# Optimization experiments

Measured on AMD Instinct MI355X. Metric: run time of the kernel, lower is better.

The kernel has to match this reference:

```python
"""Hybrid decoder layer (Hymba-style parallel head groups) with sandwich RMSNorm.

Per layer:
  h = RMSNorm_pre(x); one combined input projection h @ w_in whose columns are
  partitioned between two head groups:
    group A (GLA): 4 heads, q/k 64-dim, v 128-dim, low-rank (rank 16) data-dependent
      key-wise forget gate alpha = sigmoid(.)^(1/16), chunked causal linear attention
      (chunk 64, state carried across chunks), per-head RMSNorm and swish output gate.
    group B (SWA): 8 query heads / 2 kv heads of dim 64, causal sliding window 128,
      partial rotary (first 16 of 64 dims, theta 5e5), learned per-head attention sink,
      computed over banded 128-query blocks (current + previous key block).
  concat(group outputs) @ w_out -> RMSNorm_post -> residual add.
  Gated MLP: RMSNorm_pre -> up-projection (value|gate) -> causal depthwise conv
  (width 3) over positions -> gelu(gate) * value -> down-projection -> RMSNorm_post
  -> residual add.

Inputs: x (BATCH, SEQ, D_MODEL) float32, positions (BATCH, SEQ) int32, per-layer
parameters stacked along a leading DEPTH axis. Output: (BATCH, SEQ, D_MODEL).
"""
import jax, jax.numpy as jnp
from jax import lax
import numpy as np

D_MODEL = 1024
BATCH = 8
SEQ = 8192
DEPTH = 1

GLA_HEADS = 4
GLA_DK = 64
GLA_DV = 128
GLA_GATE_RANK = 16
GLA_TAU = 16.0
GLA_CHUNK = 64
SWA_HEADS = 8
SWA_KV_HEADS = 2
SWA_HD = 64
SWA_WINDOW = 128
SWA_BLOCK = 128
ROPE_THETA = 500000.0
ROPE_DIM = SWA_HD // 4
D_FF = 2816
CONV_WIDTH = 3
EPS = 1e-6
MAX_POS_OFFSET = 4096

GLA_QK = GLA_HEADS * GLA_DK
GLA_V = GLA_HEADS * GLA_DV
SWA_Q = SWA_HEADS * SWA_HD
SWA_KV = SWA_KV_HEADS * SWA_HD
MIX_WIDTH = GLA_V + SWA_Q
IN_SPLITS = (GLA_QK, GLA_QK, GLA_V, GLA_GATE_RANK, GLA_V, SWA_Q, SWA_KV, SWA_KV)
IN_WIDTH = GLA_QK * 2 + GLA_V * 2 + GLA_GATE_RANK + SWA_Q + SWA_KV * 2


def rmsnorm(x, w):
    xf = x.astype(jnp.float32)
    y = xf * lax.rsqrt(jnp.mean(xf * xf, axis=-1, keepdims=True) + EPS)
    return (y * w.astype(jnp.float32)).astype(x.dtype)


def partial_rotary(x, positions):
    half = ROPE_DIM // 2
    inv_freq = ROPE_THETA ** (-jnp.arange(half, dtype=jnp.float32) * (2.0 / ROPE_DIM))
    ang = positions.astype(jnp.float32)[..., None] * inv_freq
    cos = jnp.cos(ang)[:, :, None, :]
    sin = jnp.sin(ang)[:, :, None, :]
    xr = x[..., :ROPE_DIM].astype(jnp.float32)
    x1, x2 = xr[..., :half], xr[..., half:]
    rot = jnp.concatenate([x1 * cos - x2 * sin, x2 * cos + x1 * sin], axis=-1)
    return jnp.concatenate([rot.astype(x.dtype), x[..., ROPE_DIM:]], axis=-1)


def gla_chunked(q, k, v, log_a):
    """Causal GLA: S_t = diag(a_t) S_{t-1} + k_t^T v_t, o_t = q_t S_t.
    q, k, log_a: (B, T, H, dk); v: (B, T, H, dv). Returns (B, T, H, dv)."""
    B, T, H, dk = q.shape
    dv = v.shape[-1]
    C = GLA_CHUNK
    n = T // C

    def to_chunks(t):
        return t.reshape(B, n, C, H, t.shape[-1]).transpose(1, 0, 3, 2, 4).astype(jnp.float32)

    qc = to_chunks(q * (dk ** -0.5))
    kc, vc, gc = to_chunks(k), to_chunks(v), to_chunks(log_a)
    causal = jnp.tril(jnp.ones((C, C), dtype=bool))[:, :, None]

    def step(S, inp):
        qi, ki, vi, gi = inp
        b = jnp.cumsum(gi, axis=2)
        o_inter = jnp.einsum('bhcd,bhde->bhce', qi * jnp.exp(b), S)
        diff = b[:, :, :, None, :] - b[:, :, None, :, :]
        decay = jnp.exp(jnp.where(causal, diff, -jnp.inf))
        A = jnp.einsum('bhid,bhjd,bhijd->bhij', qi, ki, decay)
        o_intra = jnp.einsum('bhij,bhje->bhie', A, vi)
        b_last = b[:, :, -1:, :]
        S_new = jnp.exp(b_last[:, :, 0, :])[..., None] * S + jnp.einsum(
            'bhcd,bhce->bhde', ki * jnp.exp(b_last - b), vi)
        return S_new, o_inter + o_intra

    S0 = jnp.zeros((B, H, dk, dv), jnp.float32)
    _, o = lax.scan(step, S0, (qc, kc, vc, gc))
    return o.transpose(1, 0, 3, 2, 4).reshape(B, T, H, dv).astype(v.dtype)


def swa_sink_attention(q, k, v, sinks):
    """Causal sliding-window GQA with per-head sink logit, banded 128-query blocks.
    q: (B, T, Hq, hd); k, v: (B, T, Hkv, hd); sinks: (Hq,). Returns (B, T, Hq*hd)."""
    B, T, Hq, hd = q.shape
    Hkv = k.shape[2]
    G = Hq // Hkv
    W = SWA_BLOCK
    n = T // W
    qb = q.reshape(B, n, W, Hkv, G, hd).astype(jnp.float32)

    def with_prev(t):
        tb = t.reshape(B, n, W, Hkv, hd).astype(jnp.float32)
        prev = jnp.pad(tb, ((0, 0), (1, 0), (0, 0), (0, 0), (0, 0)))[:, :-1]
        return jnp.concatenate([prev, tb], axis=2)

    kb, vb = with_prev(k), with_prev(v)
    s = jnp.einsum('bnqhgd,bnshd->bhgnqs', qb, kb) * (hd ** -0.5)
    blk = jnp.arange(n)[:, None, None]
    qpos = blk * W + jnp.arange(W)[None, :, None]
    kpos = (blk - 1) * W + jnp.arange(2 * W)[None, None, :]
    mask = (kpos <= qpos) & (kpos > qpos - SWA_WINDOW) & (kpos >= 0)
    s = jnp.where(mask, s, -jnp.inf)
    sink = sinks.astype(jnp.float32).reshape(Hkv, G)[None, :, :, None, None]
    m = jnp.maximum(s.max(axis=-1), sink)
    p = jnp.exp(s - m[..., None])
    denom = p.sum(axis=-1) + jnp.exp(sink - m)
    o = jnp.einsum('bhgnqs,bnshd->bnqhgd', p, vb) / denom.transpose(0, 3, 4, 1, 2)[..., None]
    return o.reshape(B, T, Hq * hd).astype(q.dtype)


def causal_depthwise_conv(h, w, b):
    T = h.shape[1]
    hp = jnp.pad(h, ((0, 0), (CONV_WIDTH - 1, 0), (0, 0)))
    out = b
    for j in range(CONV_WIDTH):
        out = out + w[j] * hp[:, j:j + T]
    return out


def setup_inputs(seed: int = 0) -> dict:
    key = jax.random.key(seed)
    ks = jax.random.split(key, 18)
    nrm = jax.random.normal
    f32 = jnp.float32
    x = nrm(ks[0], (BATCH, SEQ, D_MODEL), f32)
    offs = jax.random.randint(ks[1], (BATCH, 1), 0, MAX_POS_OFFSET, dtype=jnp.int32)
    positions = (offs + jnp.arange(SEQ, dtype=jnp.int32)[None, :]).astype(jnp.int32)
    gain = lambda k_, d: 1.0 + 0.05 * nrm(k_, (DEPTH, d), f32)
    return {
        "x": x,
        "positions": positions,
        "pre_mix_norm": gain(ks[2], D_MODEL),
        "w_in": nrm(ks[3], (DEPTH, D_MODEL, IN_WIDTH), f32) * D_MODEL ** -0.5,
        "gla_gate_up": nrm(ks[4], (DEPTH, GLA_GATE_RANK, GLA_QK), f32) * GLA_GATE_RANK ** -0.5,
        "gla_gate_bias": 0.1 * nrm(ks[5], (DEPTH, GLA_QK), f32),
        "gla_out_norm": gain(ks[6], GLA_DV),
        "swa_sinks": nrm(ks[7], (DEPTH, SWA_HEADS), f32),
        "w_out": nrm(ks[8], (DEPTH, MIX_WIDTH, D_MODEL), f32) * MIX_WIDTH ** -0.5,
        "post_mix_norm": gain(ks[9], D_MODEL),
        "pre_ffn_norm": gain(ks[10], D_MODEL),
        "w_up": nrm(ks[11], (DEPTH, D_MODEL, 2 * D_FF), f32) * D_MODEL ** -0.5,
        "conv_w": nrm(ks[12], (DEPTH, CONV_WIDTH, 2 * D_FF), f32) * CONV_WIDTH ** -0.5,
        "conv_b": 0.02 * nrm(ks[13], (DEPTH, 2 * D_FF), f32),
        "w_down": nrm(ks[14], (DEPTH, D_FF, D_MODEL), f32) * D_FF ** -0.5,
        "post_ffn_norm": gain(ks[15], D_MODEL),
    }


def reference(x, positions, pre_mix_norm, w_in, gla_gate_up, gla_gate_bias, gla_out_norm,
              swa_sinks, w_out, post_mix_norm, pre_ffn_norm, w_up, conv_w, conv_b, w_down,
              post_ffn_norm):
    B, T, _ = x.shape
    split_points = np.cumsum(IN_SPLITS)[:-1].tolist()
    for l in range(DEPTH):
        h = rmsnorm(x, pre_mix_norm[l])
        proj = h @ w_in[l]
        gq, gk, gv, glr, gg, sq, sk, sv = jnp.split(proj, split_points, axis=-1)

        gate_logits = (glr @ gla_gate_up[l] + gla_gate_bias[l]).astype(jnp.float32)
        log_a = (jax.nn.log_sigmoid(gate_logits) / GLA_TAU).reshape(B, T, GLA_HEADS, GLA_DK)
        o_gla = gla_chunked(gq.reshape(B, T, GLA_HEADS, GLA_DK),
                            gk.reshape(B, T, GLA_HEADS, GLA_DK),
                            gv.reshape(B, T, GLA_HEADS, GLA_DV), log_a)
        o_gla = rmsnorm(o_gla, gla_out_norm[l]) * jax.nn.silu(gg.reshape(B, T, GLA_HEADS, GLA_DV))
        o_gla = o_gla.reshape(B, T, GLA_V)

        q = partial_rotary(sq.reshape(B, T, SWA_HEADS, SWA_HD), positions)
        k = partial_rotary(sk.reshape(B, T, SWA_KV_HEADS, SWA_HD), positions)
        v = sv.reshape(B, T, SWA_KV_HEADS, SWA_HD)
        o_swa = swa_sink_attention(q, k, v, swa_sinks[l])

        mix = jnp.concatenate([o_gla, o_swa], axis=-1) @ w_out[l]
        x = x + rmsnorm(mix, post_mix_norm[l])

        h = rmsnorm(x, pre_ffn_norm[l])
        u = causal_depthwise_conv(h @ w_up[l], conv_w[l], conv_b[l])
        val, gate = jnp.split(u, 2, axis=-1)
        y = (jax.nn.gelu(gate, approximate=True) * val) @ w_down[l]
        x = x + rmsnorm(y, post_ffn_norm[l])
    return x
```

## Files before the change

kernel.hip:

```cpp
#include <hip/hip_runtime.h>
#include <hip/hip_cooperative_groups.h>
#include <cstdio>
#include <cstdint>
namespace cg = cooperative_groups;

#ifndef MK_ONE_LAUNCH
#define MK_ONE_LAUNCH 1
#endif

constexpr int BATCH = 8, SEQ = 8192, DM = 1024, M = BATCH * SEQ;
constexpr int IN_W = 2320, NIN = 2560;
constexpr int DFF = 2816, NUP = 2 * DFF;
constexpr float EPS = 1e-6f;
constexpr float LOG2E = 1.4426950408889634f;
constexpr float QSCALE = 0.125f * LOG2E;
constexpr int UP_TILE = 254, UP_MT = 33, UP_NT = 22, UP_UNITS = BATCH * UP_MT * UP_NT;

constexpr size_t MiB = 1u << 20;
constexpr size_t WS_CTL = 0, CTL_ZERO_BYTES = 1 * MiB;
constexpr size_t WS_WIN = 2 * MiB, WS_WOUT = 7 * MiB, WS_WUP = 9 * MiB, WS_WDN = 20 * MiB;
constexpr size_t WS_GDEC = 35 * MiB;
constexpr size_t WS_ROPE = 26 * MiB, WS_RS0 = 30 * MiB, WS_RS1 = 30 * MiB + 512 * 1024, WS_PART = 31 * MiB;
constexpr size_t WS_XB = 64 * MiB;
constexpr size_t WS_GQ = 192 * MiB, WS_GK = 224 * MiB, WS_GV = 256 * MiB, WS_LA = 320 * MiB, WS_GG = 384 * MiB, WS_SQ = 448 * MiB, WS_SK = 512 * MiB, WS_SV = 528 * MiB;
// ... 72 lines not shown
                            for (int e = 0; e < 4; ++e) { const float x = v[e], ex = __builtin_amdgcn_exp2f(-__builtin_fabsf(x) * LOG2E);
                                o[e] = (__builtin_fminf(x, 0.f) - __builtin_amdgcn_logf(1.0f + ex) * 0.6931471805599453f) * (1.0f / 16.0f); }
                            *(f32x4*)(la + (size_t)row * 256 + bj * HALF + cw + 4 * n) = o; } }
            return;
        }
        bf16_t* dst0; bf16_t* dst1; int ld; float sc = 1.f; bool rot0 = false, rot1 = false, silu = false;
        if (pn == 0) { dst0 = gq; dst1 = gq + HALF; ld = 256; sc = 0.125f; }
        else if (pn == 1) { dst0 = gk; dst1 = gk + HALF; ld = 256; }
        else if (pn <= 3) { dst0 = gv + (pn - 2) * 256; dst1 = dst0 + HALF; ld = 512; }
        else if (pn <= 6) { dst0 = gg + (pn - 5) * 256; dst1 = dst0 + HALF; ld = 512; silu = true; }
        else if (pn <= 8) { dst0 = sq + (pn - 7) * 256; dst1 = dst0 + HALF; ld = 512; rot0 = rot1 = true; sc = QSCALE; }
        else { dst0 = sk; dst1 = sv; ld = 128; rot0 = true; }
        const bool rw = (wc & 1) == 0;
        const float sgn = (fq == 0) ? -1.f : 1.f;
#pragma unroll
        for (int ai = 0; ai < 2; ++ai)
#pragma unroll
            for (int m = 0; m < 4; ++m) { const int row = row0 + ai * HALF + m * 16; const float s = rs0[row];
                f32x4 c0, c1, s0, s1;
                if (rot0 && rw) { const float* rp = rope + (size_t)row * 16; c0 = *(const f32x4*)(rp); c1 = *(const f32x4*)(rp + 4); s0 = *(const f32x4*)(rp + 8); s1 = *(const f32x4*)(rp + 12); }
#pragma unroll
                for (int bj = 0; bj < 2; ++bj) { f32x4 v0 = acc[ai][bj][m][0] * s, v1 = acc[ai][bj][m][1] * s;
                    if (silu) {
#pragma unroll
                        for (int e = 0; e < 4; ++e) { v0[e] = v0[e] * sigmoidf_(v0[e]); v1[e] = v1[e] * sigmoidf_(v1[e]); } }
                    if ((bj == 0 ? rot0 : rot1) && rw) { f32x4 p0, p1;
#pragma unroll
                        for (int e = 0; e < 4; ++e) { p0[e] = shx(v0[e], 16); p1[e] = shx(v1[e], 16); }
                        if (fq < 2) { v0 = v0 * c0 + (p0 * s0) * sgn; v1 = v1 * c1 + (p1 * s1) * sgn; } }
                    v0 = v0 * sc; v1 = v1 * sc;
                    *(u32x4*)((bj == 0 ? dst0 : dst1) + (size_t)row * ld + cw) = pack8(v0, v1); } }
    }
};

struct EpiY {
    static constexpr bool PERM = true;
    bf16_t* y; float* part;
    __device__ __forceinline__ void operator()(f32x4 (&acc)[2][2][4][2], const Unit& u, int wr, int wc, int fr, int fq, PG8_LAS unsigned char*) const {
        asm volatile("" : "+v"(fr), "+v"(fq));
        const int row0 = u.arow + wr * 64 + fr, col0 = u.pn * BM + wc * 32 + 8 * fq;
#pragma unroll
        for (int ai = 0; ai < 2; ++ai)
#pragma unroll
            for (int m = 0; m < 4; ++m) { const int row = row0 + ai * HALF + m * 16; float ss = 0.f;
#pragma unroll
                for (int bj = 0; bj < 2; ++bj) { const f32x4 v0 = acc[ai][bj][m][0], v1 = acc[ai][bj][m][1];
                    ss += (v0[0] * v0[0] + v0[1] * v0[1]) + (v0[2] * v0[2] + v0[3] * v0[3]) + (v1[0] * v1[0] + v1[1] * v1[1]) + (v1[2] * v1[2] + v1[3] * v1[3]);
                    *(u32x4*)(y + (size_t)row * DM + col0 + bj * HALF) = pack8(v0, v1); }
                ss += shx(ss, 16); ss += shx(ss, 32);
                if (fq == 0) part[(size_t)row * 16 + u.pn * 4 + wc] = ss; }
    }
};

struct EpiUp {
    static constexpr bool PERM = true;
    bf16_t* act; const float* rs1; const float* cw; const float* cb;
    __device__ __forceinline__ void operator()(f32x4 (&acc)[2][2][4][2], const Unit& u, int wr, int wc, int fr, int fq, PG8_LAS unsigned char* xl) const {
        asm volatile("" : "+v"(fr), "+v"(fq));
#pragma unroll
        for (int ai = 0; ai < 2; ++ai)
#pragma unroll
            for (int m = 0; m < 4; ++m) { const float s = rs1[u.arow + ai * HALF + wr * 64 + m * 16 + fr];
#pragma unroll
                for (int bj = 0; bj < 2; ++bj)
#pragma unroll
                    for (int n = 0; n < 2; ++n) acc[ai][bj][m][n] = acc[ai][bj][m][n] * s; }
        asm volatile("" ::: "memory");
        PG8_LAS f32x4* X = (PG8_LAS f32x4*)xl;
        if (fr >= 14) {
#pragma unroll
            for (int ai = 0; ai < 2; ++ai)
#pragma unroll
                for (int bj = 0; bj < 2; ++bj)
#pragma unroll
                    for (int n = 0; n < 2; ++n) X[((((ai * 2 + wr) * 4 + wc) * 2 + (fr - 14)) * 4 + fq) * 4 + bj * 2 + n] = acc[ai][bj][3][n];
        }
        asm volatile("s_waitcnt lgkmcnt(0)" ::: "memory"); __builtin_amdgcn_s_barrier(); asm volatile("" ::: "memory");
#define DPPF(v, ctrl) __int_as_float(__builtin_amdgcn_update_dpp(0, __float_as_int(v), (ctrl), 0xf, 0xf, true))
        const int colv = u.pn * HALF + wc * 32 + 8 * fq;
        const f32x4 zero4 = (f32x4){0.f, 0.f, 0.f, 0.f};
#pragma unroll
        for (int bj = 0; bj < 2; ++bj) {
#pragma unroll
            for (int n = 0; n < 2; ++n) { const int c = bj * DFF + colv + 4 * n;
                const f32x4 pb = *(const f32x4*)(cb + c), p0 = *(const f32x4*)(cw + c), p1 = *(const f32x4*)(cw + NUP + c), p2 = *(const f32x4*)(cw + 2 * NUP + c);
#pragma unroll
                for (int ai = 0; ai < 2; ++ai) {
                    const bool has = !(wr == 0 && ai == 0);
                    const int pai = (wr == 1) ? ai : ai - 1, pwr = (wr == 1) ? 0 : 1;
                    f32x4 prev = zero4;
                    if (has && fr >= 14) prev = X[((((pai * 2 + pwr) * 4 + wc) * 2 + (fr - 14)) * 4 + fq) * 4 + bj * 2 + n];
#pragma unroll
                    for (int m = 0; m < 4; ++m) {
                        const f32x4 cur = acc[ai][bj][m][n]; f32x4 q1, q2;
#pragma unroll
                        for (int e = 0; e < 4; ++e) { q1[e] = DPPF(cur[e], 0x111) + DPPF(prev[e], 0x10F); q2[e] = DPPF(cur[e], 0x112) + DPPF(prev[e], 0x10E); }
                        const int t = u.aux + ai * HALF + wr * 64 + m * 16 + fr;
                        if (t < 1) q1 = zero4;
                        if (t < 2) q2 = zero4;
                        acc[ai][bj][m][n] = pb + p0 * q2 + p1 * q1 + p2 * cur;
                        asm volatile("" : "+v"(acc[ai][bj][m][n]));
                        prev = cur;
                    }
                    asm volatile("" ::: "memory");
                }
            }
        }
#undef DPPF
#pragma unroll
        for (int ai = 0; ai < 2; ++ai)
#pragma unroll
            for (int m = 0; m < 4; ++m) { const int lr = ai * HALF + wr * 64 + m * 16 + fr;
                f32x4 o[2];
#pragma unroll
                for (int n = 0; n < 2; ++n)
#pragma unroll
                    for (int e = 0; e < 4; ++e) { const float g = acc[ai][1][m][n][e], v = acc[ai][0][m][n][e];
                        const float z = 0.7978845608028654f * (g + 0.044715f * g * g * g);
                        o[n][e] = g * __builtin_amdgcn_rcpf(1.0f + __builtin_amdgcn_exp2f(-2.0f * LOG2E * z)) * v; }
                if (lr >= 2) *(u32x4*)(act + (size_t)(u.arow + lr) * DFF + colv) = pack8(o[0], o[1]);
                asm volatile("" ::: "memory"); }
    }
};

template <class Epi, class Sched, bool ALIGN_EPI = true, bool SP2 = true>
__device__ __forceinline__ void gemm_phase(PG8_LAS unsigned char* lds, const Gemm g, const Sched& S, const Epi& E) {
    const int tid = threadIdx.x, wid = __builtin_amdgcn_readfirstlane(tid >> 6), lane = tid & 63, wr = wid >> 2, wc = wid & 3, fr = lane & 15, fq = lane >> 4;
    const int K = g.K, nt = K / BK;
    unsigned voffA[2], voffB[2];
#pragma unroll
    for (int i = 0; i < 2; ++i) { int R, C; stage_rc(tid * 16 + i * 8192, R, C); const int Rb = Epi::PERM ? ((R & ~31) + perm32(R & 31)) : R;
        voffA[i] = (unsigned)(R * K + C) * 2u; voffB[i] = (unsigned)(Rb * K + C) * 2u; }
    const size_t kstep = (size_t)(BK * 2);
    const size_t hstep = (size_t)HALF * K * 2;
    const size_t tstep = 2 * hstep;
    const long rstep = (long)K * 2;
    const unsigned ldsw = (unsigned)wid * 1024u;
    const int aoff = lds_byte(wr * 64 + fr, fq * 8), boff = lds_byte(wc * 32 + fr, fq * 8);
#define PG8_SA(b, h) (((b) * 2 + (h)) * HTB)
#define PG8_SB(b, h) ((4 + (b) * 2 + (h)) * HTB)
#define PG8_STAGE(bufoff, gbase, voff) do { _Pragma("unroll") for (int _i = 0; _i < 2; ++_i) \
        __builtin_amdgcn_global_load_lds((const unsigned*)((const char*)(gbase) + (voff)[_i]), (PG8_LAS unsigned*)(lds + (bufoff) + ldsw + _i * 8192), 16, 0, 0); } while (0)
#define PG8_LDA(dst, b, h) do { _Pragma("unroll") for (int m = 0; m < 4; ++m) _Pragma("unroll") for (int k = 0; k < 2; ++k) dst[m][k] = *(const PG8_LAS bf16x8*)(lds + PG8_SA(b, h) + aoff + m * 2048 + k * 1024); } while (0)
#define PG8_LDB(dst, b, h) do { _Pragma("unroll") for (int n = 0; n < 2; ++n) _Pragma("unroll") for (int k = 0; k < 2; ++k) dst[n][k] = *(const PG8_LAS bf16x8*)(lds + PG8_SB(b, h) + boff + n * 2048 + k * 1024); } while (0)
#define PG8_MMA(ai, bj, At, Bt) do { __builtin_amdgcn_s_setprio(1); _Pragma("unroll") for (int m = 0; m < 4; ++m) _Pragma("unroll") for (int n = 0; n < 2; ++n) _Pragma("unroll") for (int k = 0; k < 2; ++k) \
        acc[ai][bj][m][n] = __builtin_amdgcn_mfma_f32_16x16x32_bf16(Bt[n][k], At[m][k], acc[ai][bj][m][n], 0, 0, 0); __builtin_amdgcn_s_setprio(0); } while (0)
#define PG8_WAIT_V(n) asm volatile("s_waitcnt vmcnt(" #n ")" ::: "memory")
#define PG8_WAIT_L(n) asm volatile("s_waitcnt lgkmcnt(" #n ")" ::: "memory")
#define PG8_BAR __builtin_amdgcn_s_barrier()
#define PG8_SCHED __builtin_amdgcn_sched_barrier(0)
    Unit cur, nxt; int ui = 0;
    if (!S.next(0, cur)) return;
    f32x4 acc[2][2][4][2];
#pragma unroll
    for (int a = 0; a < 2; ++a)
#pragma unroll
        for (int b = 0; b < 2; ++b)
#pragma unroll
            for (int m = 0; m < 4; ++m)
#pragma unroll
                for (int n = 0; n < 2; ++n) acc[a][b][m][n] = (f32x4){0.f, 0.f, 0.f, 0.f};
    bf16x8 At[4][2], B0[2][2], B1[2][2];
    const char* cA = (const char*)g.A + (long)cur.arow * rstep; const char* cB = (const char*)g.Bt + (size_t)cur.pn * tstep;
    if constexpr (SP2) {
        PG8_STAGE(PG8_SB(0, 0), cB, voffB); PG8_STAGE(PG8_SB(0, 1), cB + hstep, voffB); PG8_STAGE(PG8_SA(0, 0), cA, voffA); PG8_STAGE(PG8_SA(0, 1), cA + hstep, voffA);
        if (wr == 1) PG8_BAR;
        PG8_WAIT_V(2); PG8_BAR;
        PG8_STAGE(PG8_SB(1, 0), cB + kstep, voffB); PG8_STAGE(PG8_SA(1, 0), cA + kstep, voffA); PG8_STAGE(PG8_SB(1, 1), cB + hstep + kstep, voffB);
        PG8_WAIT_V(6); PG8_BAR;
    } else {
        PG8_STAGE(PG8_SB(0, 0), cB, voffB); PG8_STAGE(PG8_SA(0, 0), cA, voffA); PG8_STAGE(PG8_SB(0, 1), cB + hstep, voffB); PG8_STAGE(PG8_SA(0, 1), cA + hstep, voffA);
        if (wr == 1) PG8_BAR;
        PG8_WAIT_V(4); PG8_BAR;
        PG8_STAGE(PG8_SB(1, 0), cB + kstep, voffB); PG8_STAGE(PG8_SA(1, 0), cA + kstep, voffA); PG8_STAGE(PG8_SB(1, 1), cB + hstep + kstep, voffB);
        PG8_WAIT_V(6); PG8_BAR;
    }
    for (;;) {
        const bool has_next = S.next(ui + 1, nxt);
        const char* nA = has_next ? (const char*)g.A + (long)nxt.arow * rstep : cA; const char* nB = has_next ? (const char*)g.Bt + (size_t)nxt.pn * tstep : cB;
        for (int t = 0; t < nt; t += 2) {
            const bool last = (t == nt - 2);
            const char* a1 = cA + (size_t)(t + 1) * kstep;
            const char* a2 = last ? nA : cA + (size_t)(t + 2) * kstep; const char* b2 = last ? nB : cB + (size_t)(t + 2) * kstep;
            const char* a3 = a2 + kstep; const char* b3 = b2 + kstep;
            if constexpr (SP2) {
            PG8_LDB(B0, 0, 0); PG8_LDB(B1, 0, 1); PG8_SCHED; PG8_LDA(At, 0, 0); PG8_STAGE(PG8_SA(1, 1), a1 + hstep, voffA);
            PG8_WAIT_V(8); PG8_WAIT_L(0); PG8_BAR; PG8_MMA(0, 0, At, B0); PG8_MMA(0, 1, At, B1); PG8_BAR; PG8_SCHED;
            PG8_LDA(At, 0, 1); PG8_STAGE(PG8_SB(0, 0), b2, voffB); PG8_STAGE(PG8_SB(0, 1), b2 + hstep, voffB); PG8_STAGE(PG8_SA(0, 0), a2, voffA);
            PG8_WAIT_V(8); PG8_WAIT_L(0); PG8_BAR; PG8_MMA(1, 0, At, B0); PG8_MMA(1, 1, At, B1); PG8_BAR; PG8_SCHED;
            PG8_LDB(B0, 1, 0); PG8_LDB(B1, 1, 1); PG8_SCHED; PG8_LDA(At, 1, 0); PG8_STAGE(PG8_SA(0, 1), a2 + hstep, voffA);
            PG8_WAIT_V(8); PG8_WAIT_L(0); PG8_BAR; PG8_MMA(0, 0, At, B0); PG8_MMA(0, 1, At, B1); PG8_BAR; PG8_SCHED;
            PG8_LDA(At, 1, 1); PG8_STAGE(PG8_SB(1, 0), b3, voffB); PG8_STAGE(PG8_SB(1, 1), b3 + hstep, voffB); PG8_STAGE(PG8_SA(1, 0), a3, voffA);
            PG8_WAIT_V(8); PG8_WAIT_L(0); PG8_BAR; PG8_MMA(1, 0, At, B0); PG8_MMA(1, 1, At, B1); PG8_BAR; PG8_SCHED;
            } else {
            PG8_LDB(B0, 0, 0); PG8_SCHED; PG8_LDA(At, 0, 0); PG8_STAGE(PG8_SA(1, 1), a1 + hstep, voffA);
            PG8_WAIT_L(8); PG8_BAR; PG8_WAIT_L(0); PG8_MMA(0, 0, At, B0); PG8_BAR; PG8_SCHED;
            PG8_LDB(B1, 0, 1); PG8_STAGE(PG8_SB(0, 0), b2, voffB);
            PG8_BAR; PG8_WAIT_L(0); PG8_MMA(0, 1, At, B1); PG8_BAR;
            PG8_LDA(At, 0, 1); PG8_STAGE(PG8_SA(0, 0), a2, voffA);
            PG8_BAR; PG8_WAIT_L(0); PG8_MMA(1, 0, At, B0); PG8_BAR; PG8_SCHED;
            PG8_STAGE(PG8_SB(0, 1), b2 + hstep, voffB);
            PG8_WAIT_V(6); PG8_BAR; PG8_MMA(1, 1, At, B1); PG8_BAR;
            PG8_LDB(B0, 1, 0); PG8_SCHED; PG8_LDA(At, 1, 0); PG8_STAGE(PG8_SA(0, 1), a2 + hstep, voffA);
            PG8_WAIT_L(8); PG8_BAR; PG8_WAIT_L(0); PG8_MMA(0, 0, At, B0); PG8_BAR; PG8_SCHED;
            PG8_LDB(B1, 1, 1); PG8_STAGE(PG8_SB(1, 0), b3, voffB);
            PG8_BAR; PG8_WAIT_L(0); PG8_MMA(0, 1, At, B1); PG8_BAR;
            PG8_LDA(At, 1, 1); PG8_STAGE(PG8_SA(1, 0), a3, voffA);
            PG8_BAR; PG8_WAIT_L(0); PG8_MMA(1, 0, At, B0); PG8_BAR; PG8_SCHED;
            PG8_STAGE(PG8_SB(1, 1), b3 + hstep, voffB);
            PG8_WAIT_V(6); PG8_BAR; PG8_MMA(1, 1, At, B1); PG8_BAR;
            }
        }
        if constexpr (ALIGN_EPI) { if (wr == 0) PG8_BAR; }
        E(acc, cur, wr, wc, fr, fq, lds + STAGE_BYTES);
        if (!has_next) break;
#pragma unroll
        for (int a = 0; a < 2; ++a)
#pragma unroll
            for (int b = 0; b < 2; ++b)
#pragma unroll
                for (int m = 0; m < 4; ++m)
#pragma unroll
                    for (int n = 0; n < 2; ++n) acc[a][b][m][n] = (f32x4){0.f, 0.f, 0.f, 0.f};
        cur = nxt; cA = nA; cB = nB; ++ui;
        if constexpr (ALIGN_EPI) { if (wr == 1) PG8_BAR; }
    }
    PG8_WAIT_V(0);
    if constexpr (!ALIGN_EPI) { if (wr == 0) PG8_BAR; }
    PG8_BAR;
#undef PG8_SA
#undef PG8_SB
#undef PG8_STAGE
#undef PG8_LDA
#undef PG8_LDB
#undef PG8_MMA
#undef PG8_WAIT_V
#undef PG8_WAIT_L
#undef PG8_BAR
#undef PG8_SCHED
}
}

constexpr int NWAVES = 8, NTHREADS = NWAVES * 64;
constexpr int LDS_BYTES = 147456;
#define LAS __attribute__((address_space(3)))
typedef unsigned short bf16;
typedef unsigned v4u __attribute__((ext_vector_type(4)));
typedef unsigned v2u __attribute__((ext_vector_type(2)));
typedef float f32x4 __attribute__((ext_vector_type(4)));
#define LDS_WAIT() asm volatile("s_waitcnt lgkmcnt(0)" ::: "memory")
__device__ __forceinline__ unsigned f2bf(float f) { unsigned u = __builtin_bit_cast(unsigned, f); return (u + 0x7fffu + ((u >> 16) & 1u)) >> 16; }
__device__ __forceinline__ unsigned pk2(float lo, float hi) { return f2bf(lo) | (f2bf(hi) << 16); }
__device__ __forceinline__ float bflo(unsigned w) { return __uint_as_float(w << 16); }
__device__ __forceinline__ float bfhi(unsigned w) { return __uint_as_float(w & 0xffff0000u); }
__device__ __forceinline__ float wave_sum(float v) {
#pragma unroll
    for (int o = 1; o < 64; o <<= 1) v += __shfl_xor(v, o);
    return v;
}


typedef short bf16x8 __attribute__((ext_vector_type(8)));
typedef short s16x4 __attribute__((ext_vector_type(4)));
typedef float f32x16 __attribute__((ext_vector_type(16)));
#define MFMA32(a, b, c) __builtin_amdgcn_mfma_f32_32x32x16_bf16((a), (b), (c), 0, 0, 0)
__device__ __forceinline__ int crow(int reg, int h) { return (reg & 3) + 8 * (reg >> 2) + 4 * h; }
__device__ __forceinline__ bf16x8 rowfrag(const LAS unsigned char* tile, int stride, int row, int k0) { return *(const LAS bf16x8*)(tile + row * stride + k0 * 2); }
__device__ __forceinline__ bf16x8 trfrag(const LAS unsigned char* tile, int stride, int k0, int col0, int lane, bool perm) {
    const int g = lane >> 4, i = lane & 15, hh = g >> 1;
    const int rowA = k0 + (perm ? 4 * hh : 8 * hh) + (i >> 2), rowB = rowA + (perm ? 8 : 4), col = col0 + 16 * (g & 1) + 4 * (i & 3);
    const s16x4 lo = __builtin_bit_cast(s16x4, __builtin_amdgcn_ds_read_tr16_b64_v4i16((LAS s16x4*)(tile + rowA * stride + col * 2)));
    const s16x4 hi = __builtin_bit_cast(s16x4, __builtin_amdgcn_ds_read_tr16_b64_v4i16((LAS s16x4*)(tile + rowB * stride + col * 2)));
    return (bf16x8){lo[0], lo[1], lo[2], lo[3], hi[0], hi[1], hi[2], hi[3]};
}
typedef float f32x2_t __attribute__((ext_vector_type(2))); typedef __bf16 bf16x2_t __attribute__((ext_vector_type(2)));
__device__ __forceinline__ unsigned cvtpk_s(float lo, float hi) { f32x2_t v = {lo, hi}; bf16x2_t b = __builtin_convertvector(v, bf16x2_t); return __builtin_bit_cast(unsigned, b); }
__device__ __forceinline__ bf16x8 pack_acc8(const f32x16& x, int s) {
    v4u w; w.x = cvtpk_s(x[8 * s + 0], x[8 * s + 1]); w.y = cvtpk_s(x[8 * s + 2], x[8 * s + 3]); w.z = cvtpk_s(x[8 * s + 4], x[8 * s + 5]); w.w = cvtpk_s(x[8 * s + 6], x[8 * s + 7]);
    return __builtin_bit_cast(bf16x8, w);
}
__device__ __forceinline__ float bf2f(unsigned short h) { return __uint_as_float((unsigned)h << 16); }

constexpr int GL_T = 0;
constexpr int GL_QS = 2048, GL_KS = GL_QS + 64 * 144, GL_VT = GL_KS + 64 * 144, GL_OT = GL_VT + 64 * 272;
constexpr int GL_END = GL_OT + 64 * 528;
constexpr int SW_KS = 0, SW_VS = 256 * 144, SW_LS = 2 * 256 * 144, SW_END = SW_LS + 8 * 128;
static_assert(GL_END <= 131072 && SW_END <= 131072, "mixer LDS");

__device__ __forceinline__ void gla_prep(const float* LA, size_t row0, int h, int lane, int wave, LAS unsigned char* lds, float (&b)[8], float& blast) {
    LAS float* T = (LAS float*)(lds + GL_T);
    float run = 0.f;
#pragma unroll
    for (int i = 0; i < 8; ++i) { run += LA[(row0 + 8 * wave + i) * 256 + h * 64 + lane]; b[i] = run; }
    T[wave * 64 + lane] = run;
    __syncthreads();
    float off = 0.f, tot = 0.f;
#pragma unroll
    for (int g = 0; g < 8; ++g) { const float t = T[g * 64 + lane]; tot += t; off += (g < wave) ? t : 0.f; }
#pragma unroll
    for (int i = 0; i < 8; ++i) b[i] += off;
    blast = tot;
}

struct Args {
    const float* x; const int* pos; const float* g_pre; const float* w_in; const float* gate_up; const float* gate_bias; const float* g_gla; const float* sinks;
    const float* w_out; const float* g_postmix; const float* g_preffn; const float* w_up; const float* conv_w; const float* conv_b; const float* w_down; const float* g_postffn;
    float* out; unsigned char* ws; int ph_lo, ph_hi;
};

__device__ __forceinline__ void p0_transpose_item(const float* W, int ldw, int col0, int K, bf16* WT, int mode, int rowoff, const float* gain, LAS float* scr, int kb, int nb, int lane) {
    const int k0 = 64 * kb, n0 = 32 * nb;
#pragma unroll 8
    for (int i = 0; i < 32; ++i) { const int kk = 2 * i + (lane >> 5); float v = W[(size_t)(k0 + kk) * ldw + col0 + n0 + (lane & 31)]; if (gain) v *= gain[k0 + kk]; scr[kk * 33 + (lane & 31)] = v; }
    LDS_WAIT(); asm volatile("" ::: "memory");
    const int c = lane & 7;
#pragma unroll
    for (int j = 0; j < 4; ++j) { const int n = (lane >> 3) + 8 * j; const LAS float* s = scr + (8 * c) * 33 + n;
        v4u o; o.x = pk2(s[0 * 33], s[1 * 33]); o.y = pk2(s[2 * 33], s[3 * 33]); o.z = pk2(s[4 * 33], s[5 * 33]); o.w = pk2(s[6 * 33], s[7 * 33]);
        const int nn = n0 + n; int dr;
        if (mode == 0) dr = rowoff + nn;
        else dr = (nn < DFF) ? ((nn >> 7) * 256 + (nn & 127)) : (((nn - DFF) >> 7) * 256 + 128 + ((nn - DFF) & 127));
        *(v4u*)(WT + (size_t)dr * K + k0 + 8 * c) = o; }
    LDS_WAIT(); asm volatile("" ::: "memory");
}

__global__ void __launch_bounds__(NTHREADS, 2) fwd(Args a) {
    extern __shared__ __attribute__((aligned(16))) unsigned char lds_raw[];
    LAS unsigned char* lds = (LAS unsigned char*)lds_raw;
    const int tid = threadIdx.x, lane = tid & 63, wave = __builtin_amdgcn_readfirstlane(tid >> 6);
    const int G = gridDim.x, bid = blockIdx.x;
    const int gw = bid * NWAVES + wave, NGW = G * NWAVES;
    unsigned char* ws = a.ws;
    bf16* Wt_in = (bf16*)(ws + WS_WIN); bf16* Wt_out = (bf16*)(ws + WS_WOUT); bf16* Wt_up = (bf16*)(ws + WS_WUP); bf16* Wt_dn = (bf16*)(ws + WS_WDN);
    float* rope = (float*)(ws + WS_ROPE); float* rs0 = (float*)(ws + WS_RS0); float* rs1 = (float*)(ws + WS_RS1); float* part = (float*)(ws + WS_PART);
    bf16* XB = (bf16*)(ws + WS_XB); bf16* Y = (bf16*)(ws + WS_XB);
    bf16* GQ = (bf16*)(ws + WS_GQ); bf16* GK = (bf16*)(ws + WS_GK); bf16* GV = (bf16*)(ws + WS_GV); float* LA = (float*)(ws + WS_LA); bf16* GG = (bf16*)(ws + WS_GG);
    bf16* SQ = (bf16*)(ws + WS_SQ); bf16* SK = (bf16*)(ws + WS_SK); bf16* SV = (bf16*)(ws + WS_SV);
    bf16* ACT = (bf16*)(ws + WS_ACT); float* UT = (float*)(ws + WS_U); bf16* ST = (bf16*)(ws + WS_S); bf16* MIX = (bf16*)(ws + WS_MIX); bf16* X1B = (bf16*)(ws + WS_X1B);
    const int lo = a.ph_lo, hi = a.ph_hi;
#ifndef PH_MASK
#define PH_MASK 0x3ff
#endif
#define IN(k) (((PH_MASK >> (k)) & 1) && lo <= (k) && (k) < hi)
#define BOTH(k) (IN(k) && IN((k) + 1))
#if MK_ONE_LAUNCH
#define GRID_BAR() cg::this_grid().sync()
#else
#define GRID_BAR() do { } while (0)
#endif

    if (IN(0)) {
        LAS float* scr = (LAS float*)(lds + wave * 16384);
        constexpr int I_A = 16 * 32, I_B = 16 * 40, I_O = 16 * 32, I_U = 16 * 176, I_D = 44 * 32;
        constexpr int NITEMS = I_A + I_B + I_O + I_U + I_D;
        for (int it = gw; it < NITEMS; it += NGW) {
            int r = it;
            if (r < I_A) { p0_transpose_item(a.w_in, IN_W, 0, DM, Wt_in, 0, 0, a.g_pre, scr, r / 32, r % 32, lane); continue; } r -= I_A;
            if (r < I_B) { p0_transpose_item(a.w_in, IN_W, 1040, DM, Wt_in, 0, 1280, a.g_pre, scr, r / 40, r % 40, lane); continue; } r -= I_B;
            if (r < I_O) { p0_transpose_item(a.w_out, DM, 0, DM, Wt_out, 0, 0, nullptr, scr, r / 32, r % 32, lane); continue; } r -= I_O;
            if (r < I_U) { p0_transpose_item(a.w_up, NUP, 0, DM, Wt_up, 1, 0, a.g_preffn, scr, r / 176, r % 176, lane); continue; } r -= I_U;
            p0_transpose_item(a.w_down, DM, 0, DFF, Wt_dn, 0, 0, nullptr, scr, r / 32, r % 32, lane);
        }
        for (int idx = bid * NTHREADS + tid; idx < 256 * DM; idx += G * NTHREADS) { const int j = idx >> 10, k = idx & 1023;
            const float* wr_ = a.w_in + (size_t)k * IN_W + 1024; float s = 0.f;
#pragma unroll
            for (int r = 0; r < 16; ++r) s += wr_[r] * a.gate_up[r * 256 + j];
            Wt_in[(size_t)(1024 + j) * DM + k] = (bf16)f2bf(s * a.g_pre[k]); }
        for (int idx = bid * NTHREADS + tid; idx < M * 8; idx += G * NTHREADS) { const int row = idx >> 3, i = idx & 7;
            const float invf[8] = {1.0f, 0.1939227432012558f, 0.03760603070259094f, 0.007292664609849453f, 0.0014142135623842478f, 0.00027424818836152554f, 5.318296098266728e-05f, 1.0313386155758053e-05f};
            float inv = invf[0];
#pragma unroll
            for (int q = 1; q < 8; ++q) inv = (i == q) ? invf[q] : inv;
            const float ang = (float)a.pos[row] * inv;
            const double rev = (double)ang * 0.15915494309189535; const float fr_ = (float)(rev - __builtin_floor(rev));
            rope[(size_t)row * 16 + i] = __builtin_amdgcn_cosf(fr_); rope[(size_t)row * 16 + 8 + i] = __builtin_amdgcn_sinf(fr_); }
        for (int m = gw; m < M; m += NGW) { const f32x4* xr = (const f32x4*)(a.x + (size_t)m * DM) + lane; f32x4 v[4]; float s = 0.f;
#pragma unroll
            for (int j = 0; j < 4; ++j) { v[j] = xr[64 * j]; s += (v[j].x * v[j].x + v[j].y * v[j].y) + (v[j].z * v[j].z + v[j].w * v[j].w); }
            s = wave_sum(s); if (lane == 0) rs0[m] = 1.0f / sqrtf(s * (1.0f / DM) + EPS);
            v2u* o8 = (v2u*)(XB + (size_t)m * DM) + lane;
#pragma unroll
            for (int j = 0; j < 4; ++j) { v2u w; w.x = pk2(v[j].x, v[j].y); w.y = pk2(v[j].z, v[j].w); o8[64 * j] = w; } }
        if (BOTH(0)) GRID_BAR();
    }

    if (IN(1)) {
        pg8::Gemm g{XB, Wt_in, DM}; pg8::StaticOrder S; S.init(M, NIN, G, bid);
        pg8::EpiIn E{rs0, rope, a.gate_bias, GQ, GK, GV, GG, SQ, SK, SV, LA};
        pg8::gemm_phase<pg8::EpiIn, pg8::StaticOrder>(lds, g, S, E);
        if (BOTH(1)) GRID_BAR();
    }

    if (IN(2)) {
        for (int unit = bid; unit < 4096; unit += G) { const int bh = unit >> 7, c = unit & 127, b_ = bh >> 2, h = bh & 3; const size_t row0 = (size_t)b_ * SEQ + c * 64;
            v4u vp[2];
#pragma unroll
            for (int i = 0; i < 2; ++i) { const int pc = tid + 512 * i, r = pc >> 4, cs = pc & 15; vp[i] = *(const v4u*)(GV + (row0 + r) * 512 + h * 128 + cs * 8); }
            unsigned short kk[8];
#pragma unroll
            for (int i = 0; i < 8; ++i) kk[i] = GK[(row0 + 8 * wave + i) * 256 + h * 64 + lane];
            float bb[8], blast; gla_prep(LA, row0, h, lane, wave, lds, bb, blast);
            { float e[8];
#pragma unroll
              for (int i = 0; i < 8; ++i) e[i] = bf2f(kk[i]) * __builtin_amdgcn_exp2f((blast - bb[i]) * LOG2E);
              v4u w; w.x = pk2(e[0], e[1]); w.y = pk2(e[2], e[3]); w.z = pk2(e[4], e[5]); w.w = pk2(e[6], e[7]);
              *(LAS v4u*)(lds + GL_KS + lane * 144 + wave * 16) = w; }
#pragma unroll
            for (int i = 0; i < 2; ++i) { const int pc = tid + 512 * i, r = pc >> 4, cs = pc & 15; *(LAS v4u*)(lds + GL_VT + r * 272 + cs * 16) = vp[i]; }
            if (wave == 0) ((float*)(ws + WS_GDEC))[(size_t)unit * 64 + lane] = __builtin_amdgcn_exp2f(blast * LOG2E);
            __syncthreads();
            { const int mb = wave >> 1, nb = wave & 1, r = lane & 31, hh = lane >> 5;
              f32x16 acc = {};
#pragma unroll
              for (int ks = 0; ks < 4; ++ks) { const bf16x8 A = trfrag(lds + GL_VT, 272, 16 * ks, 32 * mb, lane, false); const bf16x8 B = rowfrag(lds + GL_KS, 144, 32 * nb + r, 16 * ks + 8 * hh); acc = MFMA32(A, B, acc); }
              float* ut = UT + (size_t)unit * 8192 + 32 * nb + r;
#pragma unroll
              for (int reg = 0; reg < 16; ++reg) ut[(32 * mb + crow(reg, hh)) * 64] = acc[reg]; }
            __syncthreads();
        }
        for (int unit = bid; unit < BATCH * 2 * 64; unit += G) { const int qb = unit & 63, kvh = (unit >> 6) & 1, b_ = unit >> 7; const size_t rowq = (size_t)b_ * SEQ + qb * 128;
#pragma unroll
            for (int i = 0; i < 4; ++i) { const int pc = tid + 512 * i, key = pc >> 3, sg = pc & 7; v4u kv = (v4u){0u, 0u, 0u, 0u}, vv = kv;
                if (qb > 0 || key >= 128) { const size_t kr = rowq - 128 + key; kv = *(const v4u*)(SK + kr * 128 + kvh * 64 + sg * 8); vv = *(const v4u*)(SV + kr * 128 + kvh * 64 + sg * 8); }
                *(LAS v4u*)(lds + SW_KS + key * 144 + sg * 16) = kv; *(LAS v4u*)(lds + SW_VS + key * 144 + sg * 16) = vv; }
            __syncthreads();
            { const int hq = kvh * 4 + (wave >> 1), r = lane & 31, hh = lane >> 5; const float sink2 = a.sinks[hq] * LOG2E; LAS float* LS = (LAS float*)(lds + SW_LS) + wave * 32;
              for (int qt = 0; qt < 2; ++qt) { const int i0 = (wave & 1) * 64 + qt * 32, kt0 = i0 >> 5;
                  bf16x8 qf[4];
#pragma unroll
                  for (int ks = 0; ks < 4; ++ks) qf[ks] = *(const bf16x8*)(SQ + (rowq + i0 + r) * 512 + hq * 64 + 16 * ks + 8 * hh);
                  f32x16 X[5];
#pragma unroll
                  for (int t = 0; t < 5; ++t) { X[t] = (f32x16){};
#pragma unroll
                      for (int ks = 0; ks < 4; ++ks) X[t] = MFMA32(rowfrag(lds + SW_KS, 144, 32 * (kt0 + t) + r, 16 * ks + 8 * hh), qf[ks], X[t]); }
                  const int kq = 128 + i0 + r; float mx = sink2;
#pragma unroll
                  for (int t = 0; t < 5; ++t)
#pragma unroll
                      for (int reg = 0; reg < 16; ++reg) { const int kx = 32 * (kt0 + t) + crow(reg, hh); const bool ok = (kx <= kq) && (kx > kq - 128) && (qb > 0 || kx >= 128);
                          const float v = ok ? X[t][reg] : -INFINITY; X[t][reg] = v; mx = __builtin_fmaxf(mx, v); }
                  mx = __builtin_fmaxf(mx, __shfl_xor(mx, 32));
                  float l = 0.f;
#pragma unroll
                  for (int t = 0; t < 5; ++t)
#pragma unroll
                      for (int reg = 0; reg < 16; ++reg) { const float pv = __builtin_amdgcn_exp2f(X[t][reg] - mx); X[t][reg] = pv; l += pv; }
                  l += __shfl_xor(l, 32); l += __builtin_amdgcn_exp2f(sink2 - mx);
                  if (hh == 0) LS[r] = l;
                  f32x16 O0 = {}, O1 = {};
#pragma unroll
                  for (int t = 0; t < 5; ++t)
#pragma unroll
                      for (int s2 = 0; s2 < 2; ++s2) { const bf16x8 pa = pack_acc8(X[t], s2);
                          O0 = MFMA32(pa, trfrag(lds + SW_VS, 144, 32 * (kt0 + t) + 16 * s2, 0, lane, true), O0);
                          O1 = MFMA32(pa, trfrag(lds + SW_VS, 144, 32 * (kt0 + t) + 16 * s2, 32, lane, true), O1); }
                  LDS_WAIT();
                  bf16* op = MIX + (rowq + i0) * DM + 512 + hq * 64 + r;
#pragma unroll
                  for (int reg = 0; reg < 16; ++reg) { const int row = crow(reg, hh); const float rl = 1.0f / LS[row];
                      op[(size_t)row * DM] = (bf16)f2bf(O0[reg] * rl); op[(size_t)row * DM + 32] = (bf16)f2bf(O1[reg] * rl); }
                  LDS_WAIT();
              } }
            __syncthreads();
        }
        if (BOTH(2)) GRID_BAR();
    }

    if (IN(3)) {
        const float* GD = (const float*)(ws + WS_GDEC);
        for (int e = bid * NTHREADS + tid; e < 32 * 4096; e += G * NTHREADS) { const int bh = e >> 12, rem = e & 4095, dv = rem >> 5, dk = (rem & 31) * 2;
            float s0 = 0.f, s1 = 0.f;
            const size_t base = (size_t)bh * 128 * 8192 + dv * 64 + dk;
#pragma unroll 8
            for (int c = 0; c < 128; ++c) { const float2 u = *(const float2*)(UT + base + (size_t)c * 8192); const float2 g = *(const float2*)(GD + ((size_t)bh * 128 + c) * 64 + dk);
                *(unsigned*)(ST + base + (size_t)c * 8192) = pk2(s0, s1);
                s0 = g.x * s0 + u.x; s1 = g.y * s1 + u.y; } }
        if (BOTH(3)) GRID_BAR();
    }

    if (IN(4)) {
        for (int unit = bid; unit < 4096; unit += G) { const int bh = unit >> 7, c = unit & 127, b_ = bh >> 2, h = bh & 3; const size_t row0 = (size_t)b_ * SEQ + c * 64;
            v4u vp[2];
#pragma unroll
            for (int i = 0; i < 2; ++i) { const int pc = tid + 512 * i, r = pc >> 4, cs = pc & 15; vp[i] = *(const v4u*)(GV + (row0 + r) * 512 + h * 128 + cs * 8); }
            unsigned short kk[8], qq[8];
#pragma unroll
            for (int i = 0; i < 8; ++i) { kk[i] = GK[(row0 + 8 * wave + i) * 256 + h * 64 + lane]; qq[i] = GQ[(row0 + 8 * wave + i) * 256 + h * 64 + lane]; }
            float bb[8], blast; gla_prep(LA, row0, h, lane, wave, lds, bb, blast);
#pragma unroll
            for (int i = 0; i < 8; ++i) { const float ep = __builtin_amdgcn_exp2f(bb[i] * LOG2E), en = __builtin_amdgcn_exp2f(-bb[i] * LOG2E);
                *(LAS unsigned short*)(lds + GL_QS + (8 * wave + i) * 144 + lane * 2) = (unsigned short)f2bf(bf2f(qq[i]) * ep);
                *(LAS unsigned short*)(lds + GL_KS + (8 * wave + i) * 144 + lane * 2) = (unsigned short)f2bf(bf2f(kk[i]) * en); }
#pragma unroll
            for (int i = 0; i < 2; ++i) { const int pc = tid + 512 * i, r = pc >> 4, cs = pc & 15; *(LAS v4u*)(lds + GL_VT + r * 272 + cs * 16) = vp[i]; }
            __syncthreads();
            { const int ib = wave >> 2, nb = wave & 3, r = lane & 31, hh = lane >> 5;
              bf16x8 st[4];
#pragma unroll
              for (int ks = 0; ks < 4; ++ks) st[ks] = *(const bf16x8*)(ST + (size_t)unit * 8192 + (32 * nb + r) * 64 + 16 * ks + 8 * hh);
              f32x16 o = {};
              for (int jb = 0; jb <= ib; ++jb) { f32x16 X = {};
#pragma unroll
                  for (int ks = 0; ks < 4; ++ks) X = MFMA32(rowfrag(lds + GL_KS, 144, 32 * jb + r, 16 * ks + 8 * hh), rowfrag(lds + GL_QS, 144, 32 * ib + r, 16 * ks + 8 * hh), X);
                  if (jb == ib) {
#pragma unroll
                      for (int reg = 0; reg < 16; ++reg) X[reg] = (crow(reg, hh) > r) ? 0.f : X[reg]; }
#pragma unroll
                  for (int s2 = 0; s2 < 2; ++s2) o = MFMA32(pack_acc8(X, s2), trfrag(lds + GL_VT, 272, 32 * jb + 16 * s2, 32 * nb, lane, true), o); }
#pragma unroll
              for (int ks = 0; ks < 4; ++ks) o = MFMA32(rowfrag(lds + GL_QS, 144, 32 * ib + r, 16 * ks + 8 * hh), st[ks], o);
              LAS float* ot = (LAS float*)(lds + GL_OT) + 32 * nb + r;
#pragma unroll
              for (int reg = 0; reg < 16; ++reg) ot[(32 * ib + crow(reg, hh)) * 132] = o[reg]; }
            __syncthreads();
            { const int row = tid >> 3, sg = tid & 7; const LAS f32x4* op = (const LAS f32x4*)(lds + GL_OT + row * 528 + sg * 64);
              f32x4 ov[4]; float ss = 0.f;
#pragma unroll
              for (int q = 0; q < 4; ++q) { ov[q] = op[q]; ss += (ov[q].x * ov[q].x + ov[q].y * ov[q].y) + (ov[q].z * ov[q].z + ov[q].w * ov[q].w); }
              ss += __shfl_xor(ss, 1); ss += __shfl_xor(ss, 2); ss += __shfl_xor(ss, 4);
              const float rs = 1.0f / sqrtf(ss * (1.0f / 128.0f) + EPS);
              const v4u g0 = *(const v4u*)(GG + (row0 + row) * 512 + h * 128 + sg * 16), g1 = *(const v4u*)(GG + (row0 + row) * 512 + h * 128 + sg * 16 + 8);
              const f32x4* wp = (const f32x4*)(a.g_gla + sg * 16); const f32x4 w0 = wp[0], w1 = wp[1], w2 = wp[2], w3 = wp[3];
              v4u o0, o1;
              o0.x = pk2(ov[0].x * rs * w0.x * bflo(g0.x), ov[0].y * rs * w0.y * bfhi(g0.x)); o0.y = pk2(ov[0].z * rs * w0.z * bflo(g0.y), ov[0].w * rs * w0.w * bfhi(g0.y));
              o0.z = pk2(ov[1].x * rs * w1.x * bflo(g0.z), ov[1].y * rs * w1.y * bfhi(g0.z)); o0.w = pk2(ov[1].z * rs * w1.z * bflo(g0.w), ov[1].w * rs * w1.w * bfhi(g0.w));
              o1.x = pk2(ov[2].x * rs * w2.x * bflo(g1.x), ov[2].y * rs * w2.y * bfhi(g1.x)); o1.y = pk2(ov[2].z * rs * w2.z * bflo(g1.y), ov[2].w * rs * w2.w * bfhi(g1.y));
              o1.z = pk2(ov[3].x * rs * w3.x * bflo(g1.z), ov[3].y * rs * w3.y * bfhi(g1.z)); o1.w = pk2(ov[3].z * rs * w3.z * bflo(g1.w), ov[3].w * rs * w3.w * bfhi(g1.w));
              bf16* mp = MIX + (row0 + row) * DM + h * 128 + sg * 16; *(v4u*)mp = o0; *(v4u*)(mp + 8) = o1; }
            __syncthreads();
        }
        if (BOTH(4)) GRID_BAR();
    }

    if (IN(5)) {
        pg8::Gemm g{MIX, Wt_out, DM}; pg8::StaticOrder S; S.init(M, DM, G, bid);
        pg8::EpiY E{Y, part};
        pg8::gemm_phase<pg8::EpiY, pg8::StaticOrder>(lds, g, S, E);
        if (BOTH(5)) GRID_BAR();
    }

    if (IN(6)) {
        for (int m = gw; m < M; m += NGW) {
            float p = (lane < 16) ? part[(size_t)m * 16 + lane] : 0.f; p = wave_sum(p);
            const float rs = 1.0f / sqrtf(p * (1.0f / DM) + EPS);
            const f32x4* xr = (const f32x4*)(a.x + (size_t)m * DM) + lane; const v2u* yr = (const v2u*)(Y + (size_t)m * DM) + lane; const f32x4* gr = (const f32x4*)a.g_postmix + lane;
            f32x4* orow = (f32x4*)(a.out + (size_t)m * DM) + lane; v2u* xb = (v2u*)(X1B + (size_t)m * DM) + lane; float s = 0.f;
#pragma unroll
            for (int j = 0; j < 4; ++j) { const f32x4 xv = xr[64 * j], gv = gr[64 * j]; const v2u yw = yr[64 * j];
                f32x4 r; r.x = xv.x + bflo(yw.x) * rs * gv.x; r.y = xv.y + bfhi(yw.x) * rs * gv.y; r.z = xv.z + bflo(yw.y) * rs * gv.z; r.w = xv.w + bfhi(yw.y) * rs * gv.w;
                s += (r.x * r.x + r.y * r.y) + (r.z * r.z + r.w * r.w);
                orow[64 * j] = r; v2u w; w.x = pk2(r.x, r.y); w.y = pk2(r.z, r.w); xb[64 * j] = w; }
            s = wave_sum(s); if (lane == 0) rs1[m] = 1.0f / sqrtf(s * (1.0f / DM) + EPS); }
        if (BOTH(6)) GRID_BAR();
    }

    if (IN(7)) {
        pg8::Gemm g{X1B, Wt_up, DM}; pg8::UpOrder S{G, bid};
        pg8::EpiUp E{ACT, rs1, a.conv_w, a.conv_b};
        pg8::gemm_phase<pg8::EpiUp, pg8::UpOrder>(lds, g, S, E);
        if (BOTH(7)) GRID_BAR();
    }

    if (IN(8)) {
        pg8::Gemm g{ACT, Wt_dn, DFF}; pg8::StaticOrder S; S.init(M, DM, G, bid);
        pg8::EpiY E{Y, part};
        pg8::gemm_phase<pg8::EpiY, pg8::StaticOrder>(lds, g, S, E);
        if (BOTH(8)) GRID_BAR();
    }

    if (IN(9)) {
        for (int m = gw; m < M; m += NGW) {
            float p = (lane < 16) ? part[(size_t)m * 16 + lane] : 0.f; p = wave_sum(p);
            const float rs = 1.0f / sqrtf(p * (1.0f / DM) + EPS);
            const v2u* yr = (const v2u*)(Y + (size_t)m * DM) + lane; const f32x4* gr = (const f32x4*)a.g_postffn + lane; f32x4* orow = (f32x4*)(a.out + (size_t)m * DM) + lane;
#pragma unroll
            for (int j = 0; j < 4; ++j) { const f32x4 xv = orow[64 * j], gv = gr[64 * j]; const v2u yw = yr[64 * j];
                f32x4 r; r.x = xv.x + bflo(yw.x) * rs * gv.x; r.y = xv.y + bfhi(yw.x) * rs * gv.y; r.z = xv.z + bflo(yw.y) * rs * gv.z; r.w = xv.w + bfhi(yw.y) * rs * gv.w;
                orow[64 * j] = r; } }
    }
#undef IN
#undef BOTH
}

constexpr int N_PHASES = 10;

extern "C" void kernel_launch(void* const* d_in, const int* in_sizes, int n_in, void* d_out, int out_size, void* d_ws, size_t ws_size, hipStream_t stream) {
    static int grid = 0;
    if (grid == 0) {
        if (n_in != 16 || in_sizes[0] != M * DM || out_size != M * DM || ws_size < WS_END) { fprintf(stderr, "kernel_launch: unexpected shapes (n_in %d, in0 %d, out %d, ws %zu); nothing launched\n", n_in, n_in > 0 ? in_sizes[0] : -1, out_size, ws_size); grid = -1; return; }
        int dev = 0, cus = 0, per_cu = 0;
        if (hipGetDevice(&dev) != hipSuccess || hipDeviceGetAttribute(&cus, hipDeviceAttributeMultiprocessorCount, dev) != hipSuccess) { grid = -1; return; }
        if (hipFuncSetAttribute((const void*)fwd, hipFuncAttributeMaxDynamicSharedMemorySize, LDS_BYTES) != hipSuccess) { fprintf(stderr, "kernel_launch: hipFuncSetAttribute failed\n"); grid = -1; return; }
        if (hipOccupancyMaxActiveBlocksPerMultiprocessor(&per_cu, (const void*)fwd, NTHREADS, LDS_BYTES) != hipSuccess || per_cu < 1) { fprintf(stderr, "kernel_launch: occupancy query says %d\n", per_cu); per_cu = 1; }
        (void)hipGetLastError();
        grid = cus * (per_cu < 1 ? 1 : per_cu);
        if (grid > cus) grid = cus;
    }
    if (grid < 0) return;
    (void)hipMemsetAsync((char*)d_ws + WS_CTL, 0, CTL_ZERO_BYTES, stream);
    Args a{};
    a.x = (const float*)d_in[0]; a.pos = (const int*)d_in[1]; a.g_pre = (const float*)d_in[2]; a.w_in = (const float*)d_in[3]; a.gate_up = (const float*)d_in[4]; a.gate_bias = (const float*)d_in[5];
    a.g_gla = (const float*)d_in[6]; a.sinks = (const float*)d_in[7]; a.w_out = (const float*)d_in[8]; a.g_postmix = (const float*)d_in[9]; a.g_preffn = (const float*)d_in[10]; a.w_up = (const float*)d_in[11];
    a.conv_w = (const float*)d_in[12]; a.conv_b = (const float*)d_in[13]; a.w_down = (const float*)d_in[14]; a.g_postffn = (const float*)d_in[15];
    a.out = (float*)d_out; a.ws = (unsigned char*)d_ws;
#if MK_ONE_LAUNCH
    a.ph_lo = 0; a.ph_hi = N_PHASES;
    void* args[] = {&a};
    hipError_t e = hipLaunchCooperativeKernel((const void*)fwd, dim3(grid), dim3(NTHREADS), args, LDS_BYTES, stream);
    if (e != hipSuccess) fprintf(stderr, "kernel_launch: cooperative launch failed: %s (grid %d)\n", hipGetErrorString(e), grid);
#else
    for (int p = 0; p < N_PHASES; ++p) { a.ph_lo = p; a.ph_hi = p + 1; hipLaunchKernelGGL(fwd, dim3(grid), dim3(NTHREADS), LDS_BYTES, stream, a); }
#endif
}
```

Before: 2.380 ms.

## Replace cooperative grid sync with hierarchical per-XCD atomic barrier

Adds a two-level grid barrier: blocks first arrive on a per-XCD counter, then one leader per XCD joins a top-level counter and releases its local waiters through a generation flag. The first barrier, after phase 0, still uses the cooperative-groups sync, and all later phase barriers use the new barrier. The aim is to cut the cost of grid-wide sync by spreading atomic contention across XCDs. It relies on a zeroed control region, hand-written release/acquire fences and a spin timeout, so a wrong fence or ordering could break correctness.

```diff
diff --git a/kernel.hip b/kernel.hip
--- a/kernel.hip
+++ b/kernel.hip
@@ -398,6 +398,71 @@
     blast = tot;
 }
 
+
+#define GAS __attribute__((address_space(1)))
+#define XB_TMO      128
+#define XB_XCNT(j)  (256  + 64 * (j))
+#define XB_XSUB(j)  (1280 + 64 * (j))
+#define XB_XGEN(j)  (2304 + 64 * (j))
+#define XB_TOP      3328
+#define XB_TOPGEN   3392
+#define XCD_BAR_WORDS 3456
+#define XB_SPIN_CAP (1u << 18)
+__device__ __forceinline__ unsigned xb_ld(unsigned* p)              { return __hip_atomic_load(p, __ATOMIC_RELAXED, __HIP_MEMORY_SCOPE_AGENT); }
+__device__ __forceinline__ unsigned xb_add(unsigned* p, unsigned v) { return __hip_atomic_fetch_add(p, v, __ATOMIC_RELAXED, __HIP_MEMORY_SCOPE_AGENT); }
+__device__ __forceinline__ unsigned xb_xcc_id() { return (unsigned)__builtin_amdgcn_s_getreg((3 << 11) | 20) & 0xFu; }
+#define XB_SPIN(cond, bar) do { unsigned _sp = 0; while (cond) { __builtin_amdgcn_s_sleep(1); \
+    if ((++_sp & 255u) == 0u) { if (xb_ld(&(bar)[XB_TMO])) break; if (_sp > XB_SPIN_CAP) { atomicAdd(&(bar)[XB_TMO], 1u); break; } } } } while (0)
+struct XcdBarrier { unsigned* bar; unsigned x; volatile LAS unsigned* st; };
+__device__ __forceinline__ XcdBarrier xcd_barrier_post(unsigned* bar, volatile LAS unsigned* st) {
+    XcdBarrier b; b.bar = bar; b.x = xb_xcc_id(); b.st = st;
+    if (threadIdx.x == 0) (void)xb_add(&bar[XB_XCNT(b.x)], 1u);
+    return b;
+}
+__device__ __forceinline__ void xcd_barrier_complete(unsigned* bar, unsigned x, unsigned& nloc, unsigned& nx) {
+    const unsigned Gn = gridDim.x * gridDim.y * gridDim.z;
+    unsigned sum, cnt, mine, sp = 0u;
+    for (;;) {
+        sum = 0u; cnt = 0u; mine = 0u;
+#pragma unroll
+        for (unsigned j = 0; j < 16; ++j) { const unsigned c = xb_ld(&bar[XB_XCNT(j)]); sum += c; cnt += (c > 0u) ? 1u : 0u; mine = (j == x) ? c : mine; }
+        if (sum == Gn) break;
+        __builtin_amdgcn_s_sleep(1);
+        if ((++sp & 255u) == 0u) { if (xb_ld(&bar[XB_TMO])) break; if (sp > XB_SPIN_CAP) { atomicAdd(&bar[XB_TMO], 1u); break; } }
+    }
+    nloc = mine > 0u ? mine : 1u; nx = cnt > 0u ? cnt : 1u;
+}
+__device__ __forceinline__ void xcd_barrier(const XcdBarrier& b) {
+    asm volatile("s_waitcnt vmcnt(0)" ::: "memory");
+    __syncthreads();
+    if (threadIdx.x == 0) {
+        unsigned* bar = b.bar;
+        __builtin_amdgcn_s_waitcnt(0);
+        unsigned nloc = b.st[0], nx = b.st[1];
+        if (nloc == 0u) { xcd_barrier_complete(bar, b.x, nloc, nx); b.st[0] = nloc; b.st[1] = nx; }
+        const unsigned old = xb_add(&bar[XB_XSUB(b.x)], 1u);
+        const unsigned gen = old / nloc;
+        if (old + 1u == (gen + 1u) * nloc) {
+            __builtin_amdgcn_fence(__ATOMIC_RELEASE, "agent");
+            asm volatile("s_waitcnt vmcnt(0)" ::: "memory");
+            const unsigned og = xb_add(&bar[XB_TOP], 1u);
+            const unsigned tg = og / nx;
+            if (og + 1u == (tg + 1u) * nx) xb_add(&bar[XB_TOPGEN], 1u);
+            else XB_SPIN(xb_ld(&bar[XB_TOPGEN]) == tg, bar);
+            __builtin_amdgcn_fence(__ATOMIC_ACQUIRE, "agent");
+            xb_add(&bar[XB_XGEN(b.x)], 1u);
+            asm volatile("s_waitcnt vmcnt(0)" ::: "memory");
+        } else {
+            XB_SPIN(xb_ld(&bar[XB_XGEN(b.x)]) == gen, bar);
+            __builtin_amdgcn_fence(__ATOMIC_ACQUIRE, "agent");
+            asm volatile("s_waitcnt vmcnt(0)" ::: "memory");
+        }
+    }
+    __syncthreads();
+}
+constexpr int CW_BAR = 4096;
+constexpr int LDS_MISC_OFF = 131072 + 12288;
+
 struct Args {
     const float* x; const int* pos; const float* g_pre; const float* w_in; const float* gate_up; const float* gate_bias; const float* g_gla; const float* sinks;
     const float* w_out; const float* g_postmix; const float* g_preffn; const float* w_up; const float* conv_w; const float* conv_b; const float* w_down; const float* g_postffn;
@@ -434,15 +499,22 @@
     bf16* SQ = (bf16*)(ws + WS_SQ); bf16* SK = (bf16*)(ws + WS_SK); bf16* SV = (bf16*)(ws + WS_SV);
     bf16* ACT = (bf16*)(ws + WS_ACT); float* UT = (float*)(ws + WS_U); bf16* ST = (bf16*)(ws + WS_S); bf16* MIX = (bf16*)(ws + WS_MIX); bf16* X1B = (bf16*)(ws + WS_X1B);
     const int lo = a.ph_lo, hi = a.ph_hi;
+#if MK_ONE_LAUNCH
+    if (tid < 64) ((LAS unsigned*)(lds + LDS_MISC_OFF))[tid] = 0u;
+    __syncthreads();
+    const XcdBarrier xbar = xcd_barrier_post((unsigned*)(ws + WS_CTL) + CW_BAR, (volatile LAS unsigned*)(lds + LDS_MISC_OFF));
+#endif
 #ifndef PH_MASK
 #define PH_MASK 0x3ff
 #endif
 #define IN(k) (((PH_MASK >> (k)) & 1) && lo <= (k) && (k) < hi)
 #define BOTH(k) (IN(k) && IN((k) + 1))
 #if MK_ONE_LAUNCH
-#define GRID_BAR() cg::this_grid().sync()
+#define GRID_BAR() xcd_barrier(xbar)
+#define GRID_BAR_CG() cg::this_grid().sync()
 #else
 #define GRID_BAR() do { } while (0)
+#define GRID_BAR_CG() do { } while (0)
 #endif
 
     if (IN(0)) {
@@ -477,7 +549,7 @@
             v2u* o8 = (v2u*)(XB + (size_t)m * DM) + lane;
 #pragma unroll
             for (int j = 0; j < 4; ++j) { v2u w; w.x = pk2(v[j].x, v[j].y); w.y = pk2(v[j].z, v[j].w); o8[64 * j] = w; } }
-        if (BOTH(0)) GRID_BAR();
+        if (BOTH(0)) GRID_BAR_CG();
     }
 
     if (IN(1)) {
```

Result: faster. 2.222 ms (-6.7%).
